# Performance work log

Hardware: AMD Instinct MI355X
Metric: run time of the kernel (lower is better)

Reference implementation:

```python
import math
import jax
import jax.numpy as jnp
from jax import lax
import numpy as np

D_MODEL = 1024
BATCH = 32
SEQ = 256
DEPTH = 4
DEC_BATCH = 2
DEC_SEQ = 2048
PAST_LEN = 512

GRID_W = 64
N_MIXERS = 3
D_INNER = 2 * D_MODEL
N_S5_LAYERS = (DEPTH + 2) // 3
N_POOL_LAYERS = (DEPTH + 1) // 3
N_MLA_LAYERS = DEPTH // 3
S5_GROUP = 16
S5_GROUPS = D_INNER // S5_GROUP
S5_STATE = 64
POOL_WINDOWS = (2, 4, 8, 16)
POOL_GROUPS = len(POOL_WINDOWS)
POOL_GROUP_W = D_INNER // POOL_GROUPS
MLA_HEADS = 16
MLA_NOPE = 128
MLA_ROPE = 64
MLA_V = 128
MLA_Q_RANK = 256
MLA_KV_RANK = 128
ROPE_THETA = 10000.0
ATTN_BLOCK = 128
NORM_EPS = 1e-6


def _f32(t):
    return t.astype(jnp.float32)


def _rmsnorm(x, g):
    xf = _f32(x)
    y = xf * lax.rsqrt(jnp.mean(xf * xf, axis=-1, keepdims=True) + NORM_EPS)
    return (y * _f32(g)).astype(x.dtype)


def _ada(cond, w, b):
    m = jax.nn.silu(cond) @ w + b
    return jnp.split(m, 3, axis=-1)


def _lin_rec(left, right):
    a_l, b_l = left
    a_r, b_r = right
    return a_r * a_l, a_r * b_l + b_r


def _s5_mixer(h, h0_re, h0_im, w_in, lam_re, lam_im, log_step, b_re, b_im, c_re, c_im,
              d_skip, glu_w, glu_b, w_out):
    bsz, n_tok, _ = h.shape
    u, z = jnp.split(h @ w_in, 2, axis=-1)
    uf = _f32(u)
    ug = uf.reshape(bsz, n_tok, S5_GROUPS, S5_GROUP).astype(jnp.complex64)
    y = _f32(d_skip) * uf
    fin_re, fin_im = [], []
    for dirn in range(2):
        lam = lax.complex(_f32(lam_re[dirn]), _f32(lam_im[dirn]))
        step = jnp.exp(_f32(log_step[dirn]))[:, None]
        lam_bar = jnp.exp(lam * step)
        b_bar = ((lam_bar - 1.0) / lam)[..., None] * lax.complex(_f32(b_re[dirn]), _f32(b_im[dirn]))
        c_mat = lax.complex(_f32(c_re[dirn]), _f32(c_im[dirn]))
        bu = jnp.einsum('blgc,gpc->blgp', ug, b_bar)
        h0 = lax.complex(_f32(h0_re[:, dirn]), _f32(h0_im[:, dirn]))
        edge = 0 if dirn == 0 else n_tok - 1
        bu = bu.at[:, edge].add(lam_bar * h0)
        a = jnp.broadcast_to(lam_bar, (1, n_tok) + lam_bar.shape)
        _, states = lax.associative_scan(_lin_rec, (a, bu), axis=1, reverse=(dirn == 1))
        y = y + jnp.einsum('blgp,gcp->blgc', states, c_mat).real.reshape(bsz, n_tok, D_INNER)
        final = states[:, n_tok - 1 - edge]
        fin_re.append(final.real)
        fin_im.append(final.imag)
    y = jax.nn.gelu(y)
    y = y * jax.nn.sigmoid(y @ _f32(glu_w) + _f32(glu_b))
    out = (y.astype(h.dtype) * jax.nn.silu(z)) @ w_out
    return out, jnp.stack(fin_re, axis=1), jnp.stack(fin_im, axis=1)


def _pool_mixer(h, w_in, pool_w, pool_scale, w_out):
    bsz, n_tok, _ = h.shape
    u, z = jnp.split(h @ w_in, 2, axis=-1)
    ug = _f32(u).reshape(bsz, n_tok, POOL_GROUPS, POOL_GROUP_W)
    cs = jnp.concatenate([jnp.zeros_like(ug[:, :1]), jnp.cumsum(ug, axis=1)], axis=1)
    t = np.arange(n_tok)
    pooled = []
    for g, win in enumerate(POOL_WINDOWS):
        lo = win // 2
        start = np.clip(t - lo, 0, n_tok)
        end = np.clip(t - lo + win, 0, n_tok)
        cnt = (end - start).astype(np.float32)[:, None]
        csg = cs[:, :, g]
        pooled.append((csg[:, end] - csg[:, start]) / cnt - ug[:, :, g])
    p = jnp.stack(pooled, axis=2)
    m = jnp.einsum('blgc,gcd->blgd', p, _f32(pool_w)).reshape(bsz, n_tok, D_INNER)
    m = m * _f32(pool_scale)
    return (m.astype(h.dtype) * jax.nn.silu(z)) @ w_out


def _rope_2d(x, n_tok):
    rows = n_tok // GRID_W
    tok = jnp.arange(rows * GRID_W)
    row = (tok // GRID_W).astype(jnp.float32)
    col = (tok % GRID_W).astype(jnp.float32)
    axis_dim = MLA_ROPE // 2
    half = axis_dim // 2
    inv = ROPE_THETA ** (-jnp.arange(half, dtype=jnp.float32) / half)
    bshape = (n_tok,) + (1,) * (x.ndim - 3) + (half,)
    xf = _f32(x)
    out = []
    for i, pos in enumerate((row, col)):
        ang = (pos[:, None] * inv).reshape(bshape)
        cos, sin = jnp.cos(ang), jnp.sin(ang)
        seg = xf[..., i * axis_dim:(i + 1) * axis_dim]
        x1, x2 = seg[..., :half], seg[..., half:]
        out += [x1 * cos - x2 * sin, x1 * sin + x2 * cos]
    return jnp.concatenate(out, axis=-1).astype(x.dtype)


def _mla_project(h, w_in, q_norm, wq_b, kv_norm):
    bsz, n_tok, _ = h.shape
    splits = [MLA_Q_RANK, MLA_Q_RANK + MLA_KV_RANK, MLA_Q_RANK + MLA_KV_RANK + MLA_ROPE]
    q_a, ckv, kpe, z = jnp.split(h @ w_in, splits, axis=-1)
    q = (_rmsnorm(q_a, q_norm) @ wq_b).reshape(bsz, n_tok, MLA_HEADS, MLA_NOPE + MLA_ROPE)
    return q[..., :MLA_NOPE], q[..., MLA_NOPE:], _rmsnorm(ckv, kv_norm), kpe, z


def _mla_expand(ckv_n, wkv_b):
    bsz, n_tok, _ = ckv_n.shape
    kv = (ckv_n @ wkv_b).reshape(bsz, n_tok, MLA_HEADS, MLA_NOPE + MLA_V)
    return kv[..., :MLA_NOPE], kv[..., MLA_NOPE:]


def _mla_attend(q_nope, q_pe, k_nope, k_pe, v):
    bsz, n_q, n_h, _ = q_nope.shape
    qb = math.gcd(n_q, ATTN_BLOCK)
    nb = n_q // qb
    scale = (MLA_NOPE + MLA_ROPE) ** -0.5

    def to_blocks(t):
        return t.reshape((bsz, nb, qb) + t.shape[2:]).swapaxes(0, 1)

    def block(qs):
        qn, qp = qs
        s = jnp.einsum('bqhd,bkhd->bhqk', qn, k_nope) + jnp.einsum('bqhr,bkr->bhqk', qp, k_pe)
        p = jax.nn.softmax(_f32(s) * scale, axis=-1)
        return jnp.einsum('bhqk,bkhd->bqhd', p.astype(v.dtype), v)

    o = lax.map(block, (to_blocks(q_nope), to_blocks(q_pe)))
    return o.swapaxes(0, 1).reshape(bsz, n_q, n_h * MLA_V)


def _mla_context(h, w_in, q_norm, wq_b, kv_norm, wkv_b, w_out):
    q_nope, q_pe, ckv_n, kpe, z = _mla_project(h, w_in, q_norm, wq_b, kv_norm)
    k_nope, v = _mla_expand(ckv_n, wkv_b)
    o = _mla_attend(q_nope, q_pe, k_nope, kpe, v)
    return (o * jax.nn.silu(z)) @ w_out, ckv_n, kpe


def _mla_latent(h, ctx_ckv, ctx_kpe, w_in, q_norm, wq_b, kv_norm, wkv_b, w_out):
    n_tok = h.shape[1]
    q_nope, q_pe, ckv_n, kpe, z = _mla_project(h, w_in, q_norm, wq_b, kv_norm)
    q_pe = _rope_2d(q_pe, n_tok)
    kpe = _rope_2d(kpe, n_tok)
    k_nope, v = _mla_expand(jnp.concatenate([ctx_ckv.astype(ckv_n.dtype), ckv_n], axis=1), wkv_b)
    k_pe = jnp.concatenate([ctx_kpe.astype(kpe.dtype), kpe], axis=1)
    o = _mla_attend(q_nope, q_pe, k_nope, k_pe, v)
    return (o * jax.nn.silu(z)) @ w_out


def setup_inputs(seed: int = 0) -> dict:
    key = jax.random.key(seed)
    ks = iter(jax.random.split(key, 48))

    def nrm(shape, scale=1.0):
        return scale * jax.random.normal(next(ks), shape, jnp.float32)

    def gain(shape):
        return 1.0 + nrm(shape, 0.02)

    G, P, W, D = S5_GROUPS, S5_STATE, D_INNER, D_MODEL
    s5_lam_im = jnp.pi * jnp.arange(P, dtype=jnp.float32) + nrm((N_S5_LAYERS, 2, G, P), 0.01)
    s5_log_step = jax.random.uniform(next(ks), (N_S5_LAYERS, 2, G), jnp.float32,
                                     math.log(1e-3), math.log(1e-1))
    mla_in = MLA_Q_RANK + MLA_KV_RANK + MLA_ROPE + W
    return {
        'x_prompt': nrm((BATCH, SEQ, D)),
        'x_sample': nrm((DEC_BATCH, DEC_SEQ, D)),
        'state_s5_re': nrm((DEC_BATCH, N_S5_LAYERS, 2, G, P), 0.1),
        'state_s5_im': nrm((DEC_BATCH, N_S5_LAYERS, 2, G, P), 0.1),
        'cache_ckv': nrm((DEC_BATCH, N_MLA_LAYERS, PAST_LEN, MLA_KV_RANK)),
        'cache_kpe': nrm((DEC_BATCH, N_MLA_LAYERS, PAST_LEN, MLA_ROPE)),
        'c': nrm((DEC_BATCH, D)),
        'c_ctx': nrm((D,)),
        'norm_g': gain((DEPTH, D)),
        'ada_w': nrm((DEPTH, D, 3 * D), 0.5 * D ** -0.5),
        'ada_b': nrm((DEPTH, 3 * D), 0.02),
        'final_norm_g': gain((D,)),
        's5_w_in': nrm((N_S5_LAYERS, D, 2 * W), D ** -0.5),
        's5_lam_re': -0.5 + nrm((N_S5_LAYERS, 2, G, P), 0.01),
        's5_lam_im': s5_lam_im,
        's5_log_step': s5_log_step,
        's5_b_re': nrm((N_S5_LAYERS, 2, G, P, S5_GROUP), (2 * S5_GROUP) ** -0.5),
        's5_b_im': nrm((N_S5_LAYERS, 2, G, P, S5_GROUP), (2 * S5_GROUP) ** -0.5),
        's5_c_re': nrm((N_S5_LAYERS, 2, G, S5_GROUP, P), (2 * P) ** -0.5),
        's5_c_im': nrm((N_S5_LAYERS, 2, G, S5_GROUP, P), (2 * P) ** -0.5),
        's5_d': nrm((N_S5_LAYERS, W)),
        's5_glu_w': nrm((N_S5_LAYERS, W, W), W ** -0.5),
        's5_glu_b': nrm((N_S5_LAYERS, W), 0.02),
        's5_w_out': nrm((N_S5_LAYERS, W, D), W ** -0.5),
        'pool_w_in': nrm((N_POOL_LAYERS, D, 2 * W), D ** -0.5),
        'pool_w': nrm((N_POOL_LAYERS, POOL_GROUPS, POOL_GROUP_W, POOL_GROUP_W), POOL_GROUP_W ** -0.5),
        'pool_scale': 1.0 + nrm((N_POOL_LAYERS, W), 0.1),
        'pool_w_out': nrm((N_POOL_LAYERS, W, D), W ** -0.5),
        'mla_w_in': nrm((N_MLA_LAYERS, D, mla_in), D ** -0.5),
        'mla_q_norm': gain((N_MLA_LAYERS, MLA_Q_RANK)),
        'mla_wq_b': nrm((N_MLA_LAYERS, MLA_Q_RANK, MLA_HEADS * (MLA_NOPE + MLA_ROPE)), MLA_Q_RANK ** -0.5),
        'mla_kv_norm': gain((N_MLA_LAYERS, MLA_KV_RANK)),
        'mla_wkv_b': nrm((N_MLA_LAYERS, MLA_KV_RANK, MLA_HEADS * (MLA_NOPE + MLA_V)), MLA_KV_RANK ** -0.5),
        'mla_w_out': nrm((N_MLA_LAYERS, MLA_HEADS * MLA_V, D), (MLA_HEADS * MLA_V) ** -0.5),
    }


def reference(x_prompt, x_sample, state_s5_re, state_s5_im, cache_ckv, cache_kpe, c, c_ctx,
              norm_g, ada_w, ada_b, final_norm_g,
              s5_w_in, s5_lam_re, s5_lam_im, s5_log_step, s5_b_re, s5_b_im, s5_c_re, s5_c_im,
              s5_d, s5_glu_w, s5_glu_b, s5_w_out,
              pool_w_in, pool_w, pool_scale, pool_w_out,
              mla_w_in, mla_q_norm, mla_wq_b, mla_kv_norm, mla_wkv_b, mla_w_out):
    xp, xs = x_prompt, x_sample
    zero_state = jnp.zeros((xp.shape[0], 2, S5_GROUPS, S5_STATE), jnp.float32)
    new_re, new_im, new_ckv, new_kpe = [], [], [], []
    for layer in range(DEPTH):
        kind = layer % N_MIXERS
        j = layer // N_MIXERS
        sh_p, sc_p, g_p = _ada(c_ctx, ada_w[layer], ada_b[layer])
        sh_s, sc_s, g_s = [t[:, None] for t in _ada(c, ada_w[layer], ada_b[layer])]
        hp = _rmsnorm(xp, norm_g[layer]) * (1 + sc_p) + sh_p
        hs = _rmsnorm(xs, norm_g[layer]) * (1 + sc_s) + sh_s
        if kind == 0:
            prm = (s5_w_in[j], s5_lam_re[j], s5_lam_im[j], s5_log_step[j], s5_b_re[j], s5_b_im[j],
                   s5_c_re[j], s5_c_im[j], s5_d[j], s5_glu_w[j], s5_glu_b[j], s5_w_out[j])
            yp, fin_re, fin_im = _s5_mixer(hp, zero_state, zero_state, *prm)
            ys, _, _ = _s5_mixer(hs, state_s5_re[:, j], state_s5_im[:, j], *prm)
            new_re.append(fin_re)
            new_im.append(fin_im)
        elif kind == 1:
            prm = (pool_w_in[j], pool_w[j], pool_scale[j], pool_w_out[j])
            yp = _pool_mixer(hp, *prm)
            ys = _pool_mixer(hs, *prm)
# ... rest of the reference not shown
```

## Files before the change

kernel.hip:

```cpp
#include <hip/hip_runtime.h>
#include <hip/hip_cooperative_groups.h>
#include <cstdio>
namespace cg = cooperative_groups;

#ifndef MK_SINGLE
#define MK_SINGLE 1
#endif

typedef unsigned short u16;
using bf16x8 = __attribute__((ext_vector_type(8))) short;
using f32x4  = __attribute__((ext_vector_type(4))) float;
using u16x4  = __attribute__((ext_vector_type(4))) unsigned short;
using u16x8  = __attribute__((ext_vector_type(8))) unsigned short;

struct Params {
  const float *x_prompt, *x_sample, *st_re, *st_im, *cache_ckv, *cache_kpe, *c, *c_ctx;
  const float *norm_g, *ada_w, *ada_b, *final_g;
  const float *s5_w_in, *s5_lam_re, *s5_lam_im, *s5_log_step, *s5_b_re, *s5_b_im, *s5_c_re, *s5_c_im;
  const float *s5_d, *s5_glu_w, *s5_glu_b, *s5_w_out;
  const float *pool_w_in, *pool_w, *pool_scale, *pool_w_out;
  const float *mla_w_in, *mla_q_norm, *mla_wq_b, *mla_kv_norm, *mla_wkv_b, *mla_w_out;
  float* out;
  char* ws;
};
// ... 40 lines not shown
__device__ __forceinline__ u16x4 pack4(f32x4 v) {
  u16x4 r;
  r[0] = f2bf(v[0]); r[1] = f2bf(v[1]); r[2] = f2bf(v[2]); r[3] = f2bf(v[3]);
  return r;
}

__device__ __forceinline__ size_t blkA(int row, int k, int KT) { return ((size_t)((row >> 8) * KT + (k >> 6)) * 256 + (row & 255)) * 64 + (k & 63); }
__device__ __forceinline__ size_t blkB(int n, int k, int KT) { return ((size_t)((n >> 7) * KT + (k >> 6)) * 128 + (n & 127)) * 64 + (k & 63); }
__device__ __forceinline__ size_t ugaddr(int tok, int ch) { return ((size_t)((ch >> 4) * 768 + (tok >> 4))) * 256 + (tok & 15) * 16 + (ch & 15); }
__device__ __forceinline__ size_t xaddr(int row, int g, int col) { return ((((size_t)g * 6 + (row >> 7)) * 4 + (col >> 6)) * 128 + (row & 127)) * 64 + (col & 63); }

#define WAIT_VM(n) asm volatile("s_waitcnt vmcnt(" #n ")" ::: "memory")
#define BARRIER()                        \
  do {                                   \
    asm volatile("" ::: "memory");       \
    __builtin_amdgcn_s_barrier();        \
    asm volatile("" ::: "memory");       \
  } while (0)

__device__ __forceinline__ void glds16(const void* g, char* l) {
  __builtin_amdgcn_global_load_lds((const unsigned*)g, (unsigned*)l, 16, 0, 0);
}

template <int WM, int WN, bool LINA, bool LINB, class AF, class BF>
__device__ __forceinline__ void gemm_loop(char* lds, int nk, AF af, BF bf, f32x4 (&acc)[4][4], int ksa = 64, int ksb = 64) {
  constexpr int BM = WM * 64, BN = WN * 64;
  constexpr int STG = (BM + BN) * 128;
  const int tid = threadIdx.x, lane = tid & 63, wid = tid >> 6;
  const int wr = wid / WN, wc = wid % WN, fr = lane & 15, fq = lane >> 4;
  const int srow = tid >> 3;
  const int skc = ((tid & 7) ^ (srow & 7)) * 8;
#pragma unroll
  for (int mi = 0; mi < 4; ++mi)
#pragma unroll
    for (int ni = 0; ni < 4; ++ni) acc[mi][ni] = f32x4{0.f, 0.f, 0.f, 0.f};

  const u16* pa[BM / 64];
  const u16* pb[BN / 64];
  if constexpr (LINA) {
#pragma unroll
    for (int i = 0; i < BM / 64; ++i) pa[i] = af(srow + i * 64, skc);
  }
  if constexpr (LINB) {
#pragma unroll
    for (int i = 0; i < BN / 64; ++i) pb[i] = bf(srow + i * 64, skc);
  }
  auto glds_one = [&](int i, int kt, char* base) {
    if (i < BM / 64)
      glds16(LINA ? pa[i] + kt * ksa : af(srow + i * 64, kt * 64 + skc), base + i * 8192);
    else
      glds16(LINB ? pb[i - BM / 64] + kt * ksb : bf(srow + (i - BM / 64) * 64, kt * 64 + skc),
             base + BM * 128 + (i - BM / 64) * 8192);
  };
  auto stage = [&](int kt, int buf) {
    char* base = lds + buf * STG + tid * 16;
#pragma unroll
    for (int i = 0; i < 6; ++i) glds_one(i, kt, base);
  };
  stage(0, 0);
  if (nk > 1) stage(1, 1);
  int cur = 0;
  for (int kt = 0; kt < nk; ++kt) {
    if (kt + 1 < nk) { WAIT_VM(6); } else { WAIT_VM(0); }
    BARRIER();
    const bool pf = kt + 2 < nk;
    char* nbase = lds + (cur >= 1 ? cur - 1 : 2) * STG + tid * 16;
    const char* sa = lds + cur * STG + (wr * 64 + fr) * 128;
    const char* sb = lds + cur * STG + BM * 128 + (wc * 64 + fr) * 128;
    const int off0 = ((0 + fq) ^ (fr & 7)) << 4, off1 = ((4 + fq) ^ (fr & 7)) << 4;
    bf16x8 a0[4], b0[4], a1[4], b1[4];
#pragma unroll
    for (int mi = 0; mi < 4; ++mi) a0[mi] = *(const bf16x8*)(sa + mi * 2048 + off0);
#pragma unroll
    for (int ni = 0; ni < 4; ++ni) b0[ni] = *(const bf16x8*)(sb + ni * 2048 + off0);
    __builtin_amdgcn_sched_barrier(0);
#pragma unroll
    for (int mi = 0; mi < 4; ++mi) {
#pragma unroll
      for (int ni = 0; ni < 4; ++ni)
        acc[mi][ni] = __builtin_amdgcn_mfma_f32_16x16x32_bf16(b0[ni], a0[mi], acc[mi][ni], 0, 0, 0);
      __builtin_amdgcn_sched_barrier(0);
      if (mi < 3) { if (pf) glds_one(mi, kt + 2, nbase); }
      else {
#pragma unroll
        for (int m2 = 0; m2 < 4; ++m2) a1[m2] = *(const bf16x8*)(sa + m2 * 2048 + off1);
#pragma unroll
        for (int n2 = 0; n2 < 4; ++n2) b1[n2] = *(const bf16x8*)(sb + n2 * 2048 + off1);
      }
      __builtin_amdgcn_sched_barrier(0);
    }
#pragma unroll
    for (int mi = 0; mi < 4; ++mi) {
#pragma unroll
      for (int ni = 0; ni < 4; ++ni)
        acc[mi][ni] = __builtin_amdgcn_mfma_f32_16x16x32_bf16(b1[ni], a1[mi], acc[mi][ni], 0, 0, 0);
      __builtin_amdgcn_sched_barrier(0);
      if (mi < 3) { if (pf) glds_one(3 + mi, kt + 2, nbase); }
      __builtin_amdgcn_sched_barrier(0);
    }
    cur = cur == 2 ? 0 : cur + 1;
  }
  BARRIER();
}

#define EPI_LOOP(WM_, WN_)                                                       \
  const int _lane = threadIdx.x & 63, _wid = threadIdx.x >> 6;                   \
  const int _wr = _wid / (WN_), _wc = _wid % (WN_), _fr = _lane & 15, _fq = _lane >> 4; \
  _Pragma("unroll") for (int mi = 0; mi < 4; ++mi) _Pragma("unroll") for (int ni = 0; ni < 4; ++ni)
#define EPI_ROW(m0) ((m0) + _wr * 64 + mi * 16 + _fr)
#define EPI_COL(n0) ((n0) + _wc * 64 + ni * 16 + _fq * 4)

__device__ __forceinline__ void ada_item(const Params& p, int item, char* lds) {
  const int tid = threadIdx.x;
  const int layer = item / 48, n0 = (item % 48) * 64;
  float* sc = (float*)lds;
  float* red = sc + 3072;
  for (int i = tid; i < 3072; i += 512) {
    int cond = i >> 10, k = i & 1023;
    float v = cond == 0 ? p.c_ctx[k] : p.c[(cond - 1) * 1024 + k];
    sc[i] = fsilu(v);
  }
  __syncthreads();
  const int cq = tid & 15, kg = tid >> 4;
  float a[3][4];
#pragma unroll
  for (int c = 0; c < 3; ++c)
// ... 290 lines not shown
    t -= n_special;
    if (t < n_ada) { ada_item(p, t, lds); continue; }
    t -= n_ada;
    if (t < n_norm) { norm_item(p, layer, t, lds); continue; }
    t -= n_norm;
    conv_item(p, layer, t, lds);
  }
}
__device__ __forceinline__ void ph_norm(const Params& p, int layer, char* lds, int bid, int nb) {
  for (int it = bid; it < 384; it += nb) norm_item(p, layer, it, lds);
}

__device__ __forceinline__ void tile_mn(int t, int MT, int NT, int& mt, int& nt) {
  int per = 8 * NT;
  int grp = t / per, r = t % per;
  int gm = MT - grp * 8; gm = gm > 8 ? 8 : gm;
  mt = grp * 8 + r % gm; nt = r / gm;
}

__device__ __forceinline__ void ph_inproj(const Params& p, char* lds, int bid, int nb) {
  const u16* h = (const u16*)(p.ws + OFF_H);
  const u16* w = (const u16*)(p.ws + W_WIN);
  u16* uz = (u16*)(p.ws + OFF_A);
  for (int l = (bid >> 3); l < 48 * 4; l += (nb >> 3)) {
    const int mt = l / 4, nt = (bid & 7) * 4 + l % 4;
    const int m0 = mt * 256, n0 = nt * 128;
    f32x4 acc[4][4];
    gemm_loop<4, 2, true, true>(lds, 16,
        [&](int r, int k) { return h + ((size_t)(mt * 16) * 256 + r) * 64 + k; },
        [&](int r, int k) { return w + ((size_t)(nt * 16) * 128 + r) * 64 + k; }, acc, 256 * 64, 128 * 64);
    EPI_LOOP(4, 2) {
      const int row = EPI_ROW(m0), col = EPI_COL(n0);
      f32x4 v = acc[mi][ni];
      if (col >= 2048) {
        v[0] = fsilu(v[0]); v[1] = fsilu(v[1]); v[2] = fsilu(v[2]); v[3] = fsilu(v[3]);
        *(u16x4*)(uz + (size_t)NT_TOK * 2048 + (size_t)row * 2048 + (col - 2048)) = pack4(v);
      } else {
        *(u16x4*)(uz + ugaddr(row, col)) = pack4(v);
      }
    }
  }
}

__device__ __forceinline__ void ph_s5g1(const Params& p, char* lds, int bid, int nb) {
  const u16* uz = (const u16*)(p.ws + OFF_A);
  u16* X = (u16*)(p.ws + OFF_C);
  for (int t = bid; t < 768; t += nb) {
    const int g = t / 6, mt = (t % 6) >> 1, nt = t & 1;
    const int m0 = mt * 256, n0 = nt * 128;
    const u16* w = (const u16*)(p.ws + B_WST) + (size_t)g * 65536;
    f32x4 acc[4][4];
    gemm_loop<4, 2, true, true>(lds, 4,
        [&](int r, int k) { return uz + ((size_t)(g * 768 + m0 + r)) * 256 + k; },
        [&](int r, int k) { return w + ((size_t)(nt * 4) * 128 + r) * 64 + k; }, acc, 64, 128 * 64);
    EPI_LOOP(4, 2) {
// ... 58 lines not shown
    const int g = t / 6, mt = t % 6;
    const int m0 = mt * 128;
    const u16* w = (const u16*)(p.ws + B_WBIG) + (size_t)g * 131072;
    f32x4 acc[4][4];
    gemm_loop<2, 4, false, true>(lds, 8,
        [&](int r, int k) {
          return k < 256 ? (const u16*)(uz + ((size_t)(g * 768 + m0 + r)) * 256 + k)
                         : X + xaddr(m0 + r, g, k - 256);
        },
        [&](int r, int k) { return w + ((size_t)((r >> 7) * 8) * 128 + (r & 127)) * 64 + k; }, acc, 64, 128 * 64);
    EPI_LOOP(2, 4) {
      const int row = EPI_ROW(m0), col = EPI_COL(0);
      f32x4 v = acc[mi][ni];
      v[0] = fgelu(v[0]); v[1] = fgelu(v[1]); v[2] = fgelu(v[2]); v[3] = fgelu(v[3]);
      *(u16x4*)(uz + ((size_t)(g * 768 + row)) * 256 + col) = pack4(v);
    }
  }
}

__device__ __forceinline__ void ph_glu(const Params& p, int j, char* lds, int bid, int nb) {
  const u16* uz = (const u16*)(p.ws + OFF_A);
  const u16* w = (const u16*)(p.ws + W_GLU);
  u16* m = (u16*)(p.ws + OFF_C);
  for (int l = (bid >> 3); l < 48 * 2; l += (nb >> 3)) {
    const int mt = l / 2, nt = (bid & 7) * 2 + l % 2;
    const int m0 = mt * 256, n0 = nt * 128;
    f32x4 acc[4][4];
    gemm_loop<4, 2, true, true>(lds, 32,
        [&](int r, int k) { return uz + ugaddr(m0 + r, k); },
        [&](int r, int k) { return w + ((size_t)(nt * 32) * 128 + r) * 64 + k; }, acc, 4 * 768 * 256, 128 * 64);
    EPI_LOOP(4, 2) {
      const int row = EPI_ROW(m0), col = EPI_COL(n0);
      f32x4 v = acc[mi][ni];
      float4 gb = *(const float4*)(p.s5_glu_b + j * 2048 + col);
      u16x4 yv = *(const u16x4*)(uz + ugaddr(row, col));
      u16x4 zv = *(const u16x4*)(uz + (size_t)NT_TOK * 2048 + (size_t)row * 2048 + col);
      f32x4 o;
      o[0] = bf2f(yv[0]) * fsigmoid(v[0] + gb.x) * bf2f(zv[0]);
      o[1] = bf2f(yv[1]) * fsigmoid(v[1] + gb.y) * bf2f(zv[1]);
      o[2] = bf2f(yv[2]) * fsigmoid(v[2] + gb.z) * bf2f(zv[2]);
      o[3] = bf2f(yv[3]) * fsigmoid(v[3] + gb.w) * bf2f(zv[3]);
      *(u16x4*)(m + blkA(row, col, 32)) = pack4(o);
    }
  }
}

__device__ __forceinline__ void ph_out(const Params& p, int layer, const u16* m, char* lds, int bid, int nb) {
  const u16* w = (const u16*)(p.ws + W_WOUT);
  const float* mod = (const float*)(p.ws + OFF_MOD);
  for (int l = (bid >> 3); l < 48 * 1; l += (nb >> 3)) {
    const int mt = l / 1, nt = (bid & 7) * 1 + l % 1;
    const int m0 = mt * 256, n0 = nt * 128;
    f32x4 acc[4][4];
    gemm_loop<4, 2, true, true>(lds, 32,
        [&](int r, int k) { return m + ((size_t)(mt * 32) * 256 + r) * 64 + k; },
        [&](int r, int k) { return w + ((size_t)(nt * 32) * 128 + r) * 64 + k; }, acc, 256 * 64, 128 * 64);
    const int cond = cond_of_row(m0);
    const float* gate = mod + (size_t)(layer * 3 + cond) * 3072 + 2048;
    EPI_LOOP(4, 2) {
      const int row = EPI_ROW(m0), col = EPI_COL(n0);
      f32x4 v = acc[mi][ni];
      float4 gt = *(const float4*)(gate + col);
      float4 xo = *(const float4*)(x_row(p, layer, row) + col);
      float4 o;
      o.x = xo.x + gt.x * v[0]; o.y = xo.y + gt.y * v[1]; o.z = xo.z + gt.z * v[2]; o.w = xo.w + gt.w * v[3];
      *(float4*)(p.out + (size_t)row * 1024 + col) = o;
    }
  }
}

__device__ __forceinline__ void ph_pool(const Params& p, int bid, int nb) {
  const u16* uz = (const u16*)(p.ws + OFF_A);
  u16* pb = (u16*)(p.ws + OFF_B);
  for (int idx = bid * 512 + threadIdx.x; idx < NT_TOK * 256; idx += nb * 512) {
    const int tok = idx >> 8, ch0 = (idx & 255) * 8;
    const int gi = ch0 >> 9, win = 2 << gi, lo = win >> 1;
    int t, L, base;
    if (tok < 8192) { L = 256; t = tok & 255; base = tok - t; }
    else { L = 2048; t = (tok - 8192) & 2047; base = tok - t; }
    int s0 = t - lo; if (s0 < 0) s0 = 0;
    int s1 = t - lo + win; if (s1 > L) s1 = L;
    float acc[8];
#pragma unroll
    for (int e = 0; e < 8; ++e) acc[e] = 0.f;
    for (int s = s0; s < s1; ++s) {
      u16x8 v = *(const u16x8*)(uz + ugaddr(base + s, ch0));
#pragma unroll
      for (int e = 0; e < 8; ++e) acc[e] += bf2f(v[e]);
    }
    const float inv = 1.f / (float)(s1 - s0);
    u16x8 self = *(const u16x8*)(uz + ugaddr(tok, ch0));
    u16x8 o;
#pragma unroll
    for (int e = 0; e < 8; ++e) o[e] = f2bf(acc[e] * inv - bf2f(self[e]));
    *(u16x8*)(pb + blkA(tok, ch0, 32)) = o;
  }
}

__device__ __forceinline__ void ph_poolmm(const Params& p, int j, char* lds, int bid, int nb) {
  const u16* pb = (const u16*)(p.ws + OFF_B);
  const u16* w = (const u16*)(p.ws + W_POOLW);
  const u16* uz = (const u16*)(p.ws + OFF_A);
  u16* m = (u16*)(p.ws + OFF_C);
  for (int l = (bid >> 3); l < 48 * 2; l += (nb >> 3)) {
    const int mt = l / 2, nt = (bid & 7) * 2 + l % 2;
    const int m0 = mt * 256, n0 = nt * 128, gi = n0 >> 9;
    f32x4 acc[4][4];
    gemm_loop<4, 2, true, true>(lds, 8,
        [&](int r, int k) { return pb + ((size_t)(mt * 32 + gi * 8) * 256 + r) * 64 + k; },
        [&](int r, int k) { return w + ((size_t)(nt * 8) * 128 + r) * 64 + k; }, acc, 256 * 64, 128 * 64);
    EPI_LOOP(4, 2) {
      const int row = EPI_ROW(m0), col = EPI_COL(n0);
      f32x4 v = acc[mi][ni];
      float4 sc = *(const float4*)(p.pool_scale + j * 2048 + col);
      u16x4 zv = *(const u16x4*)(uz + (size_t)NT_TOK * 2048 + (size_t)row * 2048 + col);
      f32x4 o;
      o[0] = v[0] * sc.x * bf2f(zv[0]); o[1] = v[1] * sc.y * bf2f(zv[1]);
      o[2] = v[2] * sc.z * bf2f(zv[2]); o[3] = v[3] * sc.w * bf2f(zv[3]);
// ... 200 lines not shown
#pragma unroll
      for (int ks = 0; ks < 6; ++ks)
        qf[qs][ks] = *(const bf16x8*)(q + (size_t)(tokq0 + wid * 32 + qs * 16 + fr) * 3072 + h * 192 + ks * 32 + fq * 8);
    f32x4 O[8][2];
#pragma unroll
    for (int d = 0; d < 8; ++d) { O[d][0] = f32x4{0, 0, 0, 0}; O[d][1] = f32x4{0, 0, 0, 0}; }
    float mrun[2] = {-1e30f, -1e30f}, lrun[2] = {0.f, 0.f};

    int koff[3], voff[2];
#pragma unroll
    for (int i = 0; i < 3; ++i) {
      int idx = tid + i * 512;
      int r = idx / 24, pos = idx - r * 24;
      int kc = (pos & ~7) | ((pos ^ r) & 7);
      koff[i] = r * 192 + kc * 8;
    }
#pragma unroll
    for (int i = 0; i < 2; ++i) {
      int idx = tid + i * 512;
      int d = idx >> 3, pos = idx & 7;
      voff[i] = d * 64 + ((pos ^ (d & 7)) * 8);
    }
    const u16* kbase = Kb + (size_t)kvbase * 192;
    auto stage = [&](int kt, int buf) {
      char* base = lds + buf * 40960 + tid * 16;
      const u16* kp = kbase + kt * (64 * 192);
      const u16* vp = vt + kt * (128 * 64);
#pragma unroll
      for (int i = 0; i < 3; ++i) glds16(kp + koff[i], base + i * 8192);
#pragma unroll
      for (int i = 0; i < 2; ++i) glds16(vp + voff[i], base + 24576 + i * 8192);
    };
    stage(0, 0);
    for (int kt = 0; kt < nkt; ++kt) {
      const int cur = kt & 1;
      if (kt + 1 < nkt) { stage(kt + 1, cur ^ 1); WAIT_VM(5); } else { WAIT_VM(0); }
      BARRIER();
      const char* kb = lds + cur * 40960;
      const char* vb = kb + 24576;
      f32x4 s[4][2];
#pragma unroll
      for (int sub = 0; sub < 4; ++sub) { s[sub][0] = f32x4{0, 0, 0, 0}; s[sub][1] = f32x4{0, 0, 0, 0}; }
#pragma unroll
      for (int ks = 0; ks < 6; ++ks) {
        const int coff = ((ks >> 1) * 8 + ((((ks & 1) * 4 + fq) ^ fr) & 7)) * 16;
#pragma unroll
        for (int sub = 0; sub < 4; ++sub) {
          bf16x8 kf = *(const bf16x8*)(kb + (sub * 16 + fr) * 384 + coff);
          s[sub][0] = __builtin_amdgcn_mfma_f32_16x16x32_bf16(kf, qf[0][ks], s[sub][0], 0, 0, 0);
          s[sub][1] = __builtin_amdgcn_mfma_f32_16x16x32_bf16(kf, qf[1][ks], s[sub][1], 0, 0, 0);
        }
      }
      bf16x8 pf[2][2];
#pragma unroll
      for (int qs = 0; qs < 2; ++qs) {
        float mx = s[0][qs][0];
#pragma unroll
        for (int sub = 0; sub < 4; ++sub)
#pragma unroll
          for (int jj = 0; jj < 4; ++jj) mx = fmaxf(mx, s[sub][qs][jj]);
        mx = fmaxf(mx, __shfl_xor(mx, 16));
        mx = fmaxf(mx, __shfl_xor(mx, 32));
        const float mnew = fmaxf(mrun[qs], mx);
        const float alpha = __builtin_amdgcn_exp2f(mrun[qs] - mnew);
        mrun[qs] = mnew;
        float ps = 0.f;
#pragma unroll
        for (int sub = 0; sub < 4; ++sub)
#pragma unroll
          for (int jj = 0; jj < 4; ++jj) {
            float e = __builtin_amdgcn_exp2f(s[sub][qs][jj] - mnew);
            s[sub][qs][jj] = e;
            ps += e;
          }
        lrun[qs] = lrun[qs] * alpha + ps;
#pragma unroll
        for (int d = 0; d < 8; ++d) { O[d][qs][0] *= alpha; O[d][qs][1] *= alpha; O[d][qs][2] *= alpha; O[d][qs][3] *= alpha; }
#pragma unroll
        for (int kbk = 0; kbk < 2; ++kbk) {
          bf16x8 f;
#pragma unroll
          for (int jj = 0; jj < 4; ++jj) {
            f[jj] = (short)f2bf(s[kbk * 2][qs][jj]);
            f[4 + jj] = (short)f2bf(s[kbk * 2 + 1][qs][jj]);
          }
          pf[kbk][qs] = f;
        }
      }
#pragma unroll
      for (int d = 0; d < 8; ++d)
#pragma unroll
        for (int kbk = 0; kbk < 2; ++kbk) {
          bf16x8 vf = *(const bf16x8*)(vb + (d * 16 + fr) * 128 + (((kbk * 4 + fq) ^ (fr & 7)) << 4));
          O[d][0] = __builtin_amdgcn_mfma_f32_16x16x32_bf16(vf, pf[kbk][0], O[d][0], 0, 0, 0);
          O[d][1] = __builtin_amdgcn_mfma_f32_16x16x32_bf16(vf, pf[kbk][1], O[d][1], 0, 0, 0);
        }
      BARRIER();
    }
#pragma unroll
    for (int qs = 0; qs < 2; ++qs) {
      float l = lrun[qs];
      l += __shfl_xor(l, 16);
      l += __shfl_xor(l, 32);
      const float il = 1.f / l;
      const int tok = tokq0 + wid * 32 + qs * 16 + fr;
#pragma unroll
      for (int d = 0; d < 8; ++d) {
        f32x4 o = O[d][qs];
        o[0] *= il; o[1] *= il; o[2] *= il; o[3] *= il;
        *(u16x4*)(ol + blkA(tok, h * 128 + d * 16 + fq * 4, 32)) = pack4(o);
      }
    }
  }
}

__device__ __forceinline__ void ph_oexp(const Params& p, char* lds, int bid, int nb) {
  const u16* ol = (const u16*)(p.ws + OFF_C);
  const u16* w = (const u16*)(p.ws + W_WUV);
  const u16* zb = (const u16*)(p.ws + OFF_B);
  u16* mo = (u16*)(p.ws + OFF_A);
  for (int l = (bid >> 3); l < 48 * 2; l += (nb >> 3)) {
// ... 140 lines not shown
    case 27: ph_final(p, bid, nb); break;
    default: break;
  }
}

template <int PH>
__device__ __forceinline__ void run_all(const Params& p, char* lds, cg::grid_group& grid, const XcdBarrier& xb, int bid, int nb) {
  if constexpr (PH < N_PHASES) {
    run_phase<PH>(p, lds, bid, nb);
#ifdef DUP_PHASE
    if constexpr (PH == DUP_PHASE) { xcd_barrier(xb); run_phase<PH>(p, lds, bid, nb); }
#endif
    if constexpr (PH + 1 < N_PHASES) {
      if constexpr (PH == 0) grid.sync(); else xcd_barrier(xb);
      run_all<PH + 1>(p, lds, grid, xb, bid, nb);
    }
  }
}

#if MK_SINGLE
__global__ void __launch_bounds__(512) k_mega(Params p) {
  __shared__ __attribute__((aligned(16))) char lds[LDS_BYTES];
  __shared__ uint4 xb_words;
  cg::grid_group grid = cg::this_grid();
  if (threadIdx.x == 0) xb_words = make_uint4(0u, 0u, 0u, 0u);
  __syncthreads();
  XcdBarrier xb = xcd_barrier_post((unsigned*)(p.ws + OFF_BAR), (volatile LAS unsigned*)&xb_words);
  run_all<0>(p, lds, grid, xb, blockIdx.x, gridDim.x);
}
#else
template <int PH>
__global__ void __launch_bounds__(512) __attribute__((amdgpu_waves_per_eu(2, 2))) k_phase(Params p) {
  __shared__ __attribute__((aligned(16))) char lds[LDS_BYTES];
  run_phase<PH>(p, lds, blockIdx.x, gridDim.x);
}
template <int PH>
static void launch_all(const Params& p, hipStream_t stream) {
  if constexpr (PH < N_PHASES) {
    k_phase<PH><<<256, 512, 0, stream>>>(p);
    launch_all<PH + 1>(p, stream);
  }
}
#endif

extern "C" void kernel_launch(void* const* d_in, const int* in_sizes, int n_in, void* d_out, int out_size,
                              void* d_ws, size_t ws_size, hipStream_t stream) {
  Params p{};
  const float** f = (const float**)&p;
  for (int i = 0; i < 34; ++i) f[i] = (const float*)d_in[i];
  p.out = (float*)d_out;
  p.ws = (char*)d_ws;
#if MK_SINGLE
  static int grid_blocks = 0;
  if (!grid_blocks) {
    int dev = 0, cus = 0, per_cu = 0;
    (void)hipGetDevice(&dev);
    (void)hipDeviceGetAttribute(&cus, hipDeviceAttributeMultiprocessorCount, dev);
    (void)hipOccupancyMaxActiveBlocksPerMultiprocessor(&per_cu, k_mega, 512, 0);
    if (per_cu > 1) per_cu = 1;
    grid_blocks = cus * per_cu;
    if (grid_blocks <= 0) grid_blocks = 256;
  }
  (void)hipMemsetAsync((char*)d_ws + OFF_BAR, 0, XCD_BAR_WORDS * 4, stream);
  void* args[] = {&p};
  hipError_t e = hipLaunchCooperativeKernel((void*)k_mega, dim3(grid_blocks), dim3(512), args, 0, stream);
  if (e != hipSuccess) fprintf(stderr, "cooperative launch failed: %s (grid %d)\n", hipGetErrorString(e), grid_blocks);
#else
  launch_all<0>(p, stream);
#endif
}
```

Baseline: 2.399 ms.

## Retile GEMMs to larger tiles, remap blocks per XCD, restructure pooling and attention prefetch

Reworks the main GEMM loop to preload LDS fragments across the barrier, and adds a double-buffered gemm_loop2 with 256-wide N tiles and variable M tiles. The in-projection, GLU and output projections move to these larger tiles with new tile-to-block mappings. Blocks get a virtual id assigned per XCD through an atomic counter, so tiles sharing operands land on the same XCD's L2. Pooling is restructured into per-wave, per-window templated units, and the attention KV prefetch is spread across the QK MFMA steps. The aim is more data reuse and better overlap, at the cost of more registers per thread and more complex indexing.

```diff
diff --git a/kernel.hip b/kernel.hip
--- a/kernel.hip
+++ b/kernel.hip
@@ -86,86 +86,170 @@
   __builtin_amdgcn_global_load_lds((const unsigned*)g, (unsigned*)l, 16, 0, 0);
 }
 
-template <int WM, int WN, bool LINA, bool LINB, class AF, class BF>
-__device__ __forceinline__ void gemm_loop(char* lds, int nk, AF af, BF bf, f32x4 (&acc)[4][4], int ksa = 64, int ksb = 64) {
-  constexpr int BM = WM * 64, BN = WN * 64;
+template <int WM, int WN, bool LINA, bool LINB, int MI = 4, class AF, class BF>
+__device__ __forceinline__ void gemm_loop(char* lds, int nk, AF af, BF bf, f32x4 (&acc)[MI][4], int ksa = 64, int ksb = 64) {
+  constexpr int BM = WM * MI * 16, BN = WN * 64;
+  constexpr int NA = BM / 64, NB = BN / 64, NG = NA + NB;
   constexpr int STG = (BM + BN) * 128;
+  static_assert(3 * STG <= LDS_BYTES, "lds");
+  static_assert(NG <= 2 * MI, "glds slots");
   const int tid = threadIdx.x, lane = tid & 63, wid = tid >> 6;
   const int wr = wid / WN, wc = wid % WN, fr = lane & 15, fq = lane >> 4;
   const int srow = tid >> 3;
   const int skc = ((tid & 7) ^ (srow & 7)) * 8;
 #pragma unroll
-  for (int mi = 0; mi < 4; ++mi)
+  for (int mi = 0; mi < MI; ++mi)
 #pragma unroll
     for (int ni = 0; ni < 4; ++ni) acc[mi][ni] = f32x4{0.f, 0.f, 0.f, 0.f};
 
-  const u16* pa[BM / 64];
-  const u16* pb[BN / 64];
+  const u16* pa[NA];
+  const u16* pb[NB];
   if constexpr (LINA) {
 #pragma unroll
-    for (int i = 0; i < BM / 64; ++i) pa[i] = af(srow + i * 64, skc);
+    for (int i = 0; i < NA; ++i) pa[i] = af(srow + i * 64, skc);
   }
   if constexpr (LINB) {
 #pragma unroll
-    for (int i = 0; i < BN / 64; ++i) pb[i] = bf(srow + i * 64, skc);
+    for (int i = 0; i < NB; ++i) pb[i] = bf(srow + i * 64, skc);
   }
   auto glds_one = [&](int i, int kt, char* base) {
-    if (i < BM / 64)
+    if (i < NA)
       glds16(LINA ? pa[i] + kt * ksa : af(srow + i * 64, kt * 64 + skc), base + i * 8192);
     else
-      glds16(LINB ? pb[i - BM / 64] + kt * ksb : bf(srow + (i - BM / 64) * 64, kt * 64 + skc),
-             base + BM * 128 + (i - BM / 64) * 8192);
+      glds16(LINB ? pb[i - NA] + kt * ksb : bf(srow + (i - NA) * 64, kt * 64 + skc),
+             base + BM * 128 + (i - NA) * 8192);
   };
   auto stage = [&](int kt, int buf) {
     char* base = lds + buf * STG + tid * 16;
 #pragma unroll
-    for (int i = 0; i < 6; ++i) glds_one(i, kt, base);
+    for (int i = 0; i < NG; ++i) glds_one(i, kt, base);
   };
+  constexpr int H1 = NG / 2;
   stage(0, 0);
   if (nk > 1) stage(1, 1);
+  if (nk > 1) { asm volatile("s_waitcnt vmcnt(%0)" ::"n"(NG) : "memory"); } else { WAIT_VM(0); }
+  BARRIER();
   int cur = 0;
+  const int rowoffA = (wr * (MI * 16) + fr) * 128, rowoffB = BM * 128 + (wc * 64 + fr) * 128;
+  const int off0 = ((0 + fq) ^ (fr & 7)) << 4, off1 = ((4 + fq) ^ (fr & 7)) << 4;
+  bf16x8 a0[MI], b0[4], a1[MI], b1[4];
+#pragma unroll
+  for (int mi = 0; mi < MI; ++mi) a0[mi] = *(const bf16x8*)(lds + rowoffA + mi * 2048 + off0);
+#pragma unroll
+  for (int ni = 0; ni < 4; ++ni) b0[ni] = *(const bf16x8*)(lds + rowoffB + ni * 2048 + off0);
   for (int kt = 0; kt < nk; ++kt) {
-    if (kt + 1 < nk) { WAIT_VM(6); } else { WAIT_VM(0); }
+    const bool pf = kt + 2 < nk;
+    const int nxt = cur == 2 ? 0 : cur + 1;
+    char* nbase = lds + (cur >= 1 ? cur - 1 : 2) * STG + tid * 16;
+    const char* sa = lds + cur * STG + rowoffA;
+    const char* sb = lds + cur * STG + rowoffB;
+#pragma unroll
+    for (int m2 = 0; m2 < MI; ++m2) a1[m2] = *(const bf16x8*)(sa + m2 * 2048 + off1);
+#pragma unroll
+    for (int n2 = 0; n2 < 4; ++n2) b1[n2] = *(const bf16x8*)(sb + n2 * 2048 + off1);
+    __builtin_amdgcn_sched_barrier(0);
+#pragma unroll
+    for (int g = 0; g < MI; ++g) {
+#pragma unroll
+      for (int ni = 0; ni < 4; ++ni)
+        acc[g][ni] = __builtin_amdgcn_mfma_f32_16x16x32_bf16(b0[ni], a0[g], acc[g][ni], 0, 0, 0);
+      __builtin_amdgcn_sched_barrier(0);
+      if (g < H1) { if (pf) glds_one(g, kt + 2, nbase); }
+      __builtin_amdgcn_sched_barrier(0);
+    }
+    asm volatile("s_waitcnt lgkmcnt(0)" ::: "memory");
+    if (pf) { asm volatile("s_waitcnt vmcnt(%0)" ::"n"(H1) : "memory"); } else { WAIT_VM(0); }
     BARRIER();
-    const bool pf = kt + 2 < nk;
-    char* nbase = lds + (cur >= 1 ? cur - 1 : 2) * STG + tid * 16;
-    const char* sa = lds + cur * STG + (wr * 64 + fr) * 128;
-    const char* sb = lds + cur * STG + BM * 128 + (wc * 64 + fr) * 128;
-    const int off0 = ((0 + fq) ^ (fr & 7)) << 4, off1 = ((4 + fq) ^ (fr & 7)) << 4;
-    bf16x8 a0[4], b0[4], a1[4], b1[4];
-#pragma unroll
-    for (int mi = 0; mi < 4; ++mi) a0[mi] = *(const bf16x8*)(sa + mi * 2048 + off0);
-#pragma unroll
-    for (int ni = 0; ni < 4; ++ni) b0[ni] = *(const bf16x8*)(sb + ni * 2048 + off0);
+    if (kt + 1 < nk) {
+      const char* na = lds + nxt * STG + rowoffA;
+      const char* nbp = lds + nxt * STG + rowoffB;
+#pragma unroll
+      for (int m2 = 0; m2 < MI; ++m2) a0[m2] = *(const bf16x8*)(na + m2 * 2048 + off0);
+#pragma unroll
+      for (int n2 = 0; n2 < 4; ++n2) b0[n2] = *(const bf16x8*)(nbp + n2 * 2048 + off0);
+    }
     __builtin_amdgcn_sched_barrier(0);
 #pragma unroll
-    for (int mi = 0; mi < 4; ++mi) {
+    for (int g = 0; g < MI; ++g) {
 #pragma unroll
       for (int ni = 0; ni < 4; ++ni)
-        acc[mi][ni] = __builtin_amdgcn_mfma_f32_16x16x32_bf16(b0[ni], a0[mi], acc[mi][ni], 0, 0, 0);
+        acc[g][ni] = __builtin_amdgcn_mfma_f32_16x16x32_bf16(b1[ni], a1[g], acc[g][ni], 0, 0, 0);
       __builtin_amdgcn_sched_barrier(0);
-      if (mi < 3) { if (pf) glds_one(mi, kt + 2, nbase); }
-      else {
-#pragma unroll
-        for (int m2 = 0; m2 < 4; ++m2) a1[m2] = *(const bf16x8*)(sa + m2 * 2048 + off1);
-#pragma unroll
-        for (int n2 = 0; n2 < 4; ++n2) b1[n2] = *(const bf16x8*)(sb + n2 * 2048 + off1);
-      }
+      if (H1 + g < NG) { if (pf) glds_one(H1 + g, kt + 2, nbase); }
       __builtin_amdgcn_sched_barrier(0);
     }
-#pragma unroll
-    for (int mi = 0; mi < 4; ++mi) {
-#pragma unroll
-      for (int ni = 0; ni < 4; ++ni)
-        acc[mi][ni] = __builtin_amdgcn_mfma_f32_16x16x32_bf16(b1[ni], a1[mi], acc[mi][ni], 0, 0, 0);
+    cur = nxt;
+  }
+}
+
+template <int MI, class AF, class BF>
+__device__ __forceinline__ void gemm_loop2(char* lds, int nk, AF af, BF bf, f32x4 (&acc)[MI][4], int ksa, int ksb) {
+  constexpr int BM = 2 * MI * 16, BN = 256;
+  constexpr int NA = BM / 64, NB = BN / 64, NG = NA + NB;
+  constexpr int STG = (BM + BN) * 128;
+  static_assert(2 * STG <= LDS_BYTES, "lds");
+  static_assert(NG <= 2 * MI, "glds slots");
+  const int tid = threadIdx.x, lane = tid & 63, wid = tid >> 6;
+  const int wr = wid >> 2, wc = wid & 3, fr = lane & 15, fq = lane >> 4;
+  const int srow = tid >> 3;
+  const int skc = ((tid & 7) ^ (srow & 7)) * 8;
+#pragma unroll
+  for (int mi = 0; mi < MI; ++mi)
+#pragma unroll
+    for (int ni = 0; ni < 4; ++ni) acc[mi][ni] = f32x4{0.f, 0.f, 0.f, 0.f};
+  const u16* pa[NA];
+  const u16* pb[NB];
+#pragma unroll
+  for (int i = 0; i < NA; ++i) pa[i] = af(srow + i * 64, skc);
+#pragma unroll
+  for (int i = 0; i < NB; ++i) pb[i] = bf(srow + i * 64, skc);
+  auto glds_one = [&](int i, int kt, char* base) {
+    if (i < NA) glds16(pa[i] + kt * ksa, base + i * 8192);
+    else glds16(pb[i - NA] + kt * ksb, base + BM * 128 + (i - NA) * 8192);
+  };
+  {
+    char* base = lds + tid * 16;
+#pragma unroll
+    for (int i = 0; i < NG; ++i) glds_one(i, 0, base);
+  }
+  const int rowoffA = (wr * (MI * 16) + fr) * 128, rowoffB = BM * 128 + (wc * 64 + fr) * 128;
+  for (int kt = 0; kt < nk; ++kt) {
+    const int cur = kt & 1;
+    WAIT_VM(0);
+    BARRIER();
+    const bool pf = kt + 1 < nk;
+    char* nbase = lds + (cur ^ 1) * STG + tid * 16;
+    const char* sa = lds + cur * STG + rowoffA;
+    const char* sb = lds + cur * STG + rowoffB;
+#pragma unroll
+    for (int ks = 0; ks < 2; ++ks) {
+      const int off = ((ks * 4 + fq) ^ (fr & 7)) << 4;
+      bf16x8 a[MI], b[4];
+#pragma unroll
+      for (int mi = 0; mi < MI; ++mi) a[mi] = *(const bf16x8*)(sa + mi * 2048 + off);
+#pragma unroll
+      for (int ni = 0; ni < 4; ++ni) b[ni] = *(const bf16x8*)(sb + ni * 2048 + off);
       __builtin_amdgcn_sched_barrier(0);
-      if (mi < 3) { if (pf) glds_one(3 + mi, kt + 2, nbase); }
-      __builtin_amdgcn_sched_barrier(0);
-    }
-    cur = cur == 2 ? 0 : cur + 1;
+#pragma unroll
+      for (int g = 0; g < MI; ++g) {
+#pragma unroll
+        for (int ni = 0; ni < 4; ++ni)
+          acc[g][ni] = __builtin_amdgcn_mfma_f32_16x16x32_bf16(b[ni], a[g], acc[g][ni], 0, 0, 0);
+        __builtin_amdgcn_sched_barrier(0);
+        if (ks * MI + g < NG) { if (pf) glds_one(ks * MI + g, kt + 1, nbase); }
+        __builtin_amdgcn_sched_barrier(0);
+      }
+    }
   }
   BARRIER();
 }
+
+#define EPI2_LOOP(MI_)                                                           \
+  const int _lane = threadIdx.x & 63, _wid = threadIdx.x >> 6;                   \
+  const int _wr = _wid >> 2, _wc = _wid & 3, _fr = _lane & 15, _fq = _lane >> 4; \
+  _Pragma("unroll") for (int mi = 0; mi < (MI_); ++mi) _Pragma("unroll") for (int ni = 0; ni < 4; ++ni)
+#define EPI2_ROW(m0, MI_) ((m0) + _wr * ((MI_) * 16) + mi * 16 + _fr)
+#define EPI2_COL(n0) ((n0) + _wc * 64 + ni * 16 + _fq * 4)
 
 #define EPI_LOOP(WM_, WN_)                                                       \
   const int _lane = threadIdx.x & 63, _wid = threadIdx.x >> 6;                   \
@@ -502,15 +586,16 @@
   const u16* h = (const u16*)(p.ws + OFF_H);
   const u16* w = (const u16*)(p.ws + W_WIN);
   u16* uz = (u16*)(p.ws + OFF_A);
-  for (int l = (bid >> 3); l < 48 * 4; l += (nb >> 3)) {
-    const int mt = l / 4, nt = (bid & 7) * 4 + l % 4;
-    const int m0 = mt * 256, n0 = nt * 128;
-    f32x4 acc[4][4];
-    gemm_loop<4, 2, true, true>(lds, 16,
-        [&](int r, int k) { return h + ((size_t)(mt * 16) * 256 + r) * 64 + k; },
-        [&](int r, int k) { return w + ((size_t)(nt * 16) * 128 + r) * 64 + k; }, acc, 256 * 64, 128 * 64);
-    EPI_LOOP(4, 2) {
-      const int row = EPI_ROW(m0), col = EPI_COL(n0);
+  for (int l = (bid >> 3); l < 96; l += (nb >> 3)) {
+    const int xi = (bid & 7) >> 2, xj = bid & 3;
+    const int mt = xi * 24 + (l >> 2), nt = xj * 4 + (l & 3);
+    const int m0 = mt * 256, n0 = nt * 256;
+    f32x4 acc[8][4];
+    gemm_loop2<8>(lds, 16,
+        [&](int r, int k) { return h + blkA(m0 + r, k, 16); },
+        [&](int r, int k) { return w + blkB(n0 + r, k, 16); }, acc, 256 * 64, 128 * 64);
+    EPI2_LOOP(8) {
+      const int row = EPI2_ROW(m0, 8), col = EPI2_COL(n0);
       f32x4 v = acc[mi][ni];
       if (col >= 2048) {
         v[0] = fsilu(v[0]); v[1] = fsilu(v[1]); v[2] = fsilu(v[2]); v[3] = fsilu(v[3]);
@@ -615,15 +700,16 @@
   const u16* uz = (const u16*)(p.ws + OFF_A);
   const u16* w = (const u16*)(p.ws + W_GLU);
   u16* m = (u16*)(p.ws + OFF_C);
-  for (int l = (bid >> 3); l < 48 * 2; l += (nb >> 3)) {
-    const int mt = l / 2, nt = (bid & 7) * 2 + l % 2;
-    const int m0 = mt * 256, n0 = nt * 128;
-    f32x4 acc[4][4];
-    gemm_loop<4, 2, true, true>(lds, 32,
+  for (int l = (bid >> 3); l < 64; l += (nb >> 3)) {
+    const int xi = (bid & 7) >> 2, xj = bid & 3;
+    const int mt = xi * 32 + (l >> 1), nt = xj * 2 + (l & 1);
+    const int m0 = mt * 192, n0 = nt * 256;
+    f32x4 acc[6][4];
+    gemm_loop2<6>(lds, 32,
         [&](int r, int k) { return uz + ugaddr(m0 + r, k); },
-        [&](int r, int k) { return w + ((size_t)(nt * 32) * 128 + r) * 64 + k; }, acc, 4 * 768 * 256, 128 * 64);
-    EPI_LOOP(4, 2) {
-      const int row = EPI_ROW(m0), col = EPI_COL(n0);
+        [&](int r, int k) { return w + blkB(n0 + r, k, 32); }, acc, 4 * 768 * 256, 128 * 64);
+    EPI2_LOOP(6) {
+      const int row = EPI2_ROW(m0, 6), col = EPI2_COL(n0);
       f32x4 v = acc[mi][ni];
       float4 gb = *(const float4*)(p.s5_glu_b + j * 2048 + col);
       u16x4 yv = *(const u16x4*)(uz + ugaddr(row, col));
@@ -641,52 +727,76 @@
 __device__ __forceinline__ void ph_out(const Params& p, int layer, const u16* m, char* lds, int bid, int nb) {
   const u16* w = (const u16*)(p.ws + W_WOUT);
   const float* mod = (const float*)(p.ws + OFF_MOD);
-  for (int l = (bid >> 3); l < 48 * 1; l += (nb >> 3)) {
-    const int mt = l / 1, nt = (bid & 7) * 1 + l % 1;
-    const int m0 = mt * 256, n0 = nt * 128;
-    f32x4 acc[4][4];
-    gemm_loop<4, 2, true, true>(lds, 32,
-        [&](int r, int k) { return m + ((size_t)(mt * 32) * 256 + r) * 64 + k; },
-        [&](int r, int k) { return w + ((size_t)(nt * 32) * 128 + r) * 64 + k; }, acc, 256 * 64, 128 * 64);
-    const int cond = cond_of_row(m0);
-    const float* gate = mod + (size_t)(layer * 3 + cond) * 3072 + 2048;
-    EPI_LOOP(4, 2) {
-      const int row = EPI_ROW(m0), col = EPI_COL(n0);
-      f32x4 v = acc[mi][ni];
-      float4 gt = *(const float4*)(gate + col);
-      float4 xo = *(const float4*)(x_row(p, layer, row) + col);
-      float4 o;
-      o.x = xo.x + gt.x * v[0]; o.y = xo.y + gt.y * v[1]; o.z = xo.z + gt.z * v[2]; o.w = xo.w + gt.w * v[3];
-      *(float4*)(p.out + (size_t)row * 1024 + col) = o;
-    }
-  }
-}
-
+  for (int t = bid; t < 256; t += nb) {
+    const int mt = (t & 7) * 8 + (t >> 5), nt = (t >> 3) & 3;
+    const int m0 = mt * 192, n0 = nt * 256;
+    f32x4 acc[6][4];
+    gemm_loop2<6>(lds, 32,
+        [&](int r, int k) { return m + blkA(m0 + r, k, 32); },
+        [&](int r, int k) { return w + blkB(n0 + r, k, 32); }, acc, 256 * 64, 128 * 64);
+    const int lane = threadIdx.x & 63, wid = threadIdx.x >> 6;
+    const int wr = wid >> 2, wc = wid & 3, fr = lane & 15, fq = lane >> 4;
+#pragma unroll
+    for (int mi = 0; mi < 6; ++mi) {
+      const int row = m0 + wr * 96 + mi * 16 + fr;
+      const float* gate = mod + (size_t)(layer * 3 + cond_of_row(row)) * 3072 + 2048;
+      const float* xo_p = x_row(p, layer, row);
+#pragma unroll
+      for (int ni = 0; ni < 4; ++ni) {
+        const int col = n0 + wc * 64 + ni * 16 + fq * 4;
+        f32x4 v = acc[mi][ni];
+        float4 gt = *(const float4*)(gate + col);
+        float4 xo = *(const float4*)(xo_p + col);
+        float4 o;
+        o.x = xo.x + gt.x * v[0]; o.y = xo.y + gt.y * v[1]; o.z = xo.z + gt.z * v[2]; o.w = xo.w + gt.w * v[3];
+        *(float4*)(p.out + (size_t)row * 1024 + col) = o;
+      }
+    }
+  }
+}
+
+template <int WIN>
+__device__ __forceinline__ void pool_unit(const u16* uz, u16* pb, int g, int tok, int half) {
+  int t, L, base;
+  if (tok < 8192) { L = 256; t = tok & 255; base = tok - t; }
+  else { L = 2048; t = (tok - 8192) & 2047; base = tok - t; }
+  constexpr int lo = WIN / 2;
+  const int ch0 = g * 16 + half * 8;
+  float acc[8];
+#pragma unroll
+  for (int e = 0; e < 8; ++e) acc[e] = 0.f;
+  u16x8 self;
+#pragma unroll
+  for (int i = 0; i < WIN; ++i) {
+    const int sp = t - lo + i;
+    const bool valid = sp >= 0 && sp < L;
+    const int sc = sp < 0 ? 0 : (sp >= L ? L - 1 : sp);
+    u16x8 v = *(const u16x8*)(uz + ugaddr(base + sc, ch0));
+    if (i == lo) self = v;
+    const float wgt = valid ? 1.f : 0.f;
+#pragma unroll
+    for (int e = 0; e < 8; ++e) acc[e] += wgt * bf2f(v[e]);
+  }
+  int s0 = t - lo; if (s0 < 0) s0 = 0;
+  int s1 = t - lo + WIN; if (s1 > L) s1 = L;
+  const float inv = 1.f / (float)(s1 - s0);
+  u16x8 o;
+#pragma unroll
+  for (int e = 0; e < 8; ++e) o[e] = f2bf(acc[e] * inv - bf2f(self[e]));
+  *(u16x8*)(pb + blkA(tok, ch0, 32)) = o;
+}
 __device__ __forceinline__ void ph_pool(const Params& p, int bid, int nb) {
   const u16* uz = (const u16*)(p.ws + OFF_A);
   u16* pb = (u16*)(p.ws + OFF_B);
-  for (int idx = bid * 512 + threadIdx.x; idx < NT_TOK * 256; idx += nb * 512) {
-    const int tok = idx >> 8, ch0 = (idx & 255) * 8;
-    const int gi = ch0 >> 9, win = 2 << gi, lo = win >> 1;
-    int t, L, base;
-    if (tok < 8192) { L = 256; t = tok & 255; base = tok - t; }
-    else { L = 2048; t = (tok - 8192) & 2047; base = tok - t; }
-    int s0 = t - lo; if (s0 < 0) s0 = 0;
-    int s1 = t - lo + win; if (s1 > L) s1 = L;
-    float acc[8];
-#pragma unroll
-    for (int e = 0; e < 8; ++e) acc[e] = 0.f;
-    for (int s = s0; s < s1; ++s) {
-      u16x8 v = *(const u16x8*)(uz + ugaddr(base + s, ch0));
-#pragma unroll
-      for (int e = 0; e < 8; ++e) acc[e] += bf2f(v[e]);
-    }
-    const float inv = 1.f / (float)(s1 - s0);
-    u16x8 self = *(const u16x8*)(uz + ugaddr(tok, ch0));
-    u16x8 o;
-#pragma unroll
-    for (int e = 0; e < 8; ++e) o[e] = f2bf(acc[e] * inv - bf2f(self[e]));
-    *(u16x8*)(pb + blkA(tok, ch0, 32)) = o;
+  const int lane = threadIdx.x & 63, wid = threadIdx.x >> 6;
+  for (int u = bid * 8 + wid; u < 128 * 384; u += nb * 8) {
+    const int g = u / 384, run = u % 384;
+    const int tok = run * 32 + (lane >> 1), half = lane & 1;
+    const int gi = g >> 5;
+    if (gi == 0) pool_unit<2>(uz, pb, g, tok, half);
+    else if (gi == 1) pool_unit<4>(uz, pb, g, tok, half);
+    else if (gi == 2) pool_unit<8>(uz, pb, g, tok, half);
+    else pool_unit<16>(uz, pb, g, tok, half);
   }
 }
 
@@ -933,20 +1043,18 @@
       voff[i] = d * 64 + ((pos ^ (d & 7)) * 8);
     }
     const u16* kbase = Kb + (size_t)kvbase * 192;
-    auto stage = [&](int kt, int buf) {
+    auto glds_kv = [&](int i, int kt, int buf) {
       char* base = lds + buf * 40960 + tid * 16;
-      const u16* kp = kbase + kt * (64 * 192);
-      const u16* vp = vt + kt * (128 * 64);
-#pragma unroll
-      for (int i = 0; i < 3; ++i) glds16(kp + koff[i], base + i * 8192);
-#pragma unroll
-      for (int i = 0; i < 2; ++i) glds16(vp + voff[i], base + 24576 + i * 8192);
+      if (i < 3) glds16(kbase + kt * (64 * 192) + koff[i], base + i * 8192);
+      else glds16(vt + kt * (128 * 64) + voff[i - 3], base + 24576 + (i - 3) * 8192);
     };
-    stage(0, 0);
+#pragma unroll
+    for (int i = 0; i < 5; ++i) glds_kv(i, 0, 0);
     for (int kt = 0; kt < nkt; ++kt) {
       const int cur = kt & 1;
-      if (kt + 1 < nkt) { stage(kt + 1, cur ^ 1); WAIT_VM(5); } else { WAIT_VM(0); }
+      WAIT_VM(0);
       BARRIER();
+      const bool pfn = kt + 1 < nkt;
       const char* kb = lds + cur * 40960;
       const char* vb = kb + 24576;
       f32x4 s[4][2];
@@ -960,6 +1068,11 @@
           bf16x8 kf = *(const bf16x8*)(kb + (sub * 16 + fr) * 384 + coff);
           s[sub][0] = __builtin_amdgcn_mfma_f32_16x16x32_bf16(kf, qf[0][ks], s[sub][0], 0, 0, 0);
           s[sub][1] = __builtin_amdgcn_mfma_f32_16x16x32_bf16(kf, qf[1][ks], s[sub][1], 0, 0, 0);
+        }
+        if (ks < 5) {
+          __builtin_amdgcn_sched_barrier(0);
+          if (pfn) glds_kv(ks, kt + 1, cur ^ 1);
+          __builtin_amdgcn_sched_barrier(0);
         }
       }
       bf16x8 pf[2][2];
@@ -1006,8 +1119,8 @@
           O[d][0] = __builtin_amdgcn_mfma_f32_16x16x32_bf16(vf, pf[kbk][0], O[d][0], 0, 0, 0);
           O[d][1] = __builtin_amdgcn_mfma_f32_16x16x32_bf16(vf, pf[kbk][1], O[d][1], 0, 0, 0);
         }
-      BARRIER();
-    }
+    }
+    BARRIER();
 #pragma unroll
     for (int qs = 0; qs < 2; ++qs) {
       float l = lrun[qs];
@@ -1194,11 +1307,28 @@
 __global__ void __launch_bounds__(512) k_mega(Params p) {
   __shared__ __attribute__((aligned(16))) char lds[LDS_BYTES];
   __shared__ uint4 xb_words;
+  __shared__ int s_vbid;
   cg::grid_group grid = cg::this_grid();
-  if (threadIdx.x == 0) xb_words = make_uint4(0u, 0u, 0u, 0u);
+  unsigned* bar = (unsigned*)(p.ws + OFF_BAR);
+  if (threadIdx.x == 0) {
+    xb_words = make_uint4(0u, 0u, 0u, 0u);
+    const unsigned x = xb_xcc_id() & 7u;
+    const unsigned j = atomicAdd(&bar[XCD_BAR_WORDS + 64 * x], 1u);
+    s_vbid = (int)(j * 8u + x);
+  }
   __syncthreads();
-  XcdBarrier xb = xcd_barrier_post((unsigned*)(p.ws + OFF_BAR), (volatile LAS unsigned*)&xb_words);
-  run_all<0>(p, lds, grid, xb, blockIdx.x, gridDim.x);
+  XcdBarrier xb = xcd_barrier_post(bar, (volatile LAS unsigned*)&xb_words);
+  const int nb = gridDim.x;
+  run_phase<0>(p, lds, blockIdx.x, nb);
+  grid.sync();
+  int vb = s_vbid;
+  {
+    bool ok = (nb & 7) == 0;
+#pragma unroll
+    for (int x = 0; x < 8; ++x) ok = ok && (xb_ld(&bar[XCD_BAR_WORDS + 64 * x]) == (unsigned)(nb >> 3));
+    if (!ok) vb = blockIdx.x;
+  }
+  run_all<1>(p, lds, grid, xb, vb, nb);
 }
 #else
 template <int PH>
@@ -1233,7 +1363,7 @@
     grid_blocks = cus * per_cu;
     if (grid_blocks <= 0) grid_blocks = 256;
   }
-  (void)hipMemsetAsync((char*)d_ws + OFF_BAR, 0, XCD_BAR_WORDS * 4, stream);
+  (void)hipMemsetAsync((char*)d_ws + OFF_BAR, 0, (XCD_BAR_WORDS + 8 * 64) * 4, stream);
   void* args[] = {&p};
   hipError_t e = hipLaunchCooperativeKernel((void*)k_mega, dim3(grid_blocks), dim3(512), args, 0, stream);
   if (e != hipSuccess) fprintf(stderr, "cooperative launch failed: %s (grid %d)\n", hipGetErrorString(e), grid_blocks);
```

Result: faster. 2.230 ms (-7.0%).
